# Kernel optimization log

Hardware: AMD Instinct MI355X
Metric: run time of the kernel (lower is better)

## Reference

```python
"""YOCO-style hybrid decoder trunk: HGRN2 self-decoder layer(s) followed by FoX
forgetting-attention cross-decoder layer(s). The cross-decoder layers share one K/V
(plus per-head forget-gate cumulative sums) computed from the residual stream after
the last HGRN2 layer. Each layer is a single mixer sub-layer with a Mamba-style SiLU
gate path, pre-RMSNorm with adaLN shift/scale/gate from a per-sequence condition c.

Inputs:  x (BATCH, SEQ, D_MODEL), c (BATCH, D_MODEL), stacked per-layer weights.
Output:  (BATCH, SEQ, D_MODEL).
"""
import jax, jax.numpy as jnp
from jax import lax

D_MODEL = 1024
BATCH = 8
SEQ = 4096
DEPTH = 2

EXPAND = 2
WIDTH = EXPAND * D_MODEL
HEAD_DIM = 128
A_HEADS = WIDTH // HEAD_DIM
B_HEADS = WIDTH // HEAD_DIM
N_A = DEPTH // 2
N_B = DEPTH - N_A
CHUNK = 64
Q_BLOCK = 128
EPS = 1e-6


def _rms(x, g):
    xf = x.astype(jnp.float32)
    y = xf * lax.rsqrt(jnp.mean(xf * xf, axis=-1, keepdims=True) + EPS)
    return (y * g.astype(jnp.float32)).astype(x.dtype)


def _ada(c, w, b):
    return jax.nn.silu(c) @ w + b


def _hgrn2(h, w_in, lb, onorm_g, w_out):
    """HGRN2: S_t = diag(f_t) S_{t-1} + (1-f_t)^T i_t, o_t = S_t^T q_t, chunkwise."""
    bsz, s, _ = h.shape
    f32 = jnp.float32
    q, fz, i, g = jnp.split(h @ w_in, 4, axis=-1)
    fz = fz.astype(f32)
    logf = jnp.log(lb + (1.0 - lb) * jax.nn.sigmoid(fz))
    k = (1.0 - lb) * jax.nn.sigmoid(-fz)

    def hc(t):
        return t.reshape(bsz, s // CHUNK, CHUNK, A_HEADS, HEAD_DIM).transpose(0, 3, 1, 2, 4)

    q, k, v, logf = hc(q.astype(f32)), hc(k), hc(i.astype(f32)), hc(logf)
    b = jnp.cumsum(logf, axis=3)
    b_last = b[:, :, :, -1:, :]
    q_dec = q * jnp.exp(b)
    k_in = k * jnp.exp(-b)
    k_st = k * jnp.exp(b_last - b)
    causal = jnp.tril(jnp.ones((CHUNK, CHUNK), dtype=bool))
    att = jnp.where(causal, jnp.einsum('bhnck,bhnsk->bhncs', q_dec, k_in), 0.0)
    o_intra = jnp.einsum('bhncs,bhnsv->bhncv', att, v)

    def step(state, xs):
        qd, ks, vv, dl = xs
        o = jnp.einsum('bhck,bhkv->bhcv', qd, state)
        state = dl[..., None] * state + jnp.einsum('bhck,bhcv->bhkv', ks, vv)
        return state, o

    xs = (jnp.moveaxis(q_dec, 2, 0), jnp.moveaxis(k_st, 2, 0), jnp.moveaxis(v, 2, 0),
          jnp.moveaxis(jnp.exp(b_last[:, :, :, 0, :]), 2, 0))
    s0 = jnp.zeros((bsz, A_HEADS, HEAD_DIM, HEAD_DIM), f32)
    _, o_inter = lax.scan(step, s0, xs)
    o = o_intra + jnp.moveaxis(o_inter, 0, 2)
    o = o.transpose(0, 2, 3, 1, 4).reshape(bsz, s, A_HEADS, HEAD_DIM)
    o = _rms(o, onorm_g.reshape(A_HEADS, HEAD_DIM)).reshape(bsz, s, WIDTH).astype(h.dtype)
    return (o * jax.nn.silu(g)) @ w_out


def _shared_kv(x, c, kv_mod_w, kv_mod_b, kv_norm_g, kv_w, kv_fb, k_norm_g):
    """Key-side quantities shared by every FoX layer: normed K, V, cumulative log forget F."""
    bsz, s, _ = x.shape
    shift, scale = jnp.split(_ada(c, kv_mod_w, kv_mod_b), 2, axis=-1)
    h = _rms(x, kv_norm_g) * (1.0 + scale[:, None]) + shift[:, None]
    proj = h @ kv_w
    k = proj[..., :WIDTH].reshape(bsz, s, B_HEADS, HEAD_DIM)
    v = proj[..., WIDTH:2 * WIDTH].reshape(bsz, s, B_HEADS, HEAD_DIM)
    fl = proj[..., 2 * WIDTH:] + kv_fb
    k = _rms(k, k_norm_g).transpose(0, 2, 1, 3)
    v = v.transpose(0, 2, 1, 3)
    F = jnp.cumsum(jax.nn.log_sigmoid(fl.astype(jnp.float32)), axis=1).transpose(0, 2, 1)
    return k, v, F


def _fox(h, w_in, q_norm_g, w_out, k, v, F):
    """Forgetting attention: logit[t,s] = q_t.k_s/sqrt(d) + F_t - F_s, causal, 128-query blocks."""
    bsz, s, _ = h.shape
    q, g = jnp.split(h @ w_in, 2, axis=-1)
    q = _rms(q.reshape(bsz, s, B_HEADS, HEAD_DIM), q_norm_g).transpose(0, 2, 1, 3)
    scale = HEAD_DIM ** -0.5
    outs = []
    for blk in range(s // Q_BLOCK):
        lo, hi = blk * Q_BLOCK, (blk + 1) * Q_BLOCK
        logits = (jnp.einsum('bhqd,bhkd->bhqk', q[:, :, lo:hi], k[:, :, :hi]).astype(jnp.float32) * scale
                  + (F[:, :, lo:hi, None] - F[:, :, None, :hi]))
        mask = (lo + jnp.arange(Q_BLOCK))[:, None] >= jnp.arange(hi)[None, :]
        p = jax.nn.softmax(jnp.where(mask, logits, -jnp.inf), axis=-1)
        outs.append(jnp.einsum('bhqk,bhkd->bhqd', p.astype(v.dtype), v[:, :, :hi]))
    o = jnp.concatenate(outs, axis=2).transpose(0, 2, 1, 3).reshape(bsz, s, WIDTH)
    return (o * jax.nn.silu(g)) @ w_out


def setup_inputs(seed: int = 0) -> dict:
    key = jax.random.key(seed)
    ks = jax.random.split(key, 20)
    n = jax.random.normal
    D, W = D_MODEL, WIDTH
    return {
        "x": n(ks[0], (BATCH, SEQ, D), jnp.float32),
        "c": n(ks[1], (BATCH, D), jnp.float32),
        "mod_w": n(ks[2], (DEPTH, D, 3 * D), jnp.float32) * (0.3 * D ** -0.5),
        "mod_b": n(ks[3], (DEPTH, 3 * D), jnp.float32) * 0.02,
        "norm_g": 1.0 + 0.02 * n(ks[4], (DEPTH, D), jnp.float32),
        "a_w_in": n(ks[5], (N_A, D, 4 * W), jnp.float32) * D ** -0.5,
        "a_lb_logits": 0.5 * n(ks[6], (N_A + 1, W), jnp.float32),
        "a_onorm_g": 1.0 + 0.02 * n(ks[7], (N_A, W), jnp.float32),
        "a_w_out": n(ks[8], (N_A, W, D), jnp.float32) * W ** -0.5,
        "kv_mod_w": n(ks[9], (D, 2 * D), jnp.float32) * (0.3 * D ** -0.5),
        "kv_mod_b": n(ks[10], (2 * D,), jnp.float32) * 0.02,
        "kv_norm_g": 1.0 + 0.02 * n(ks[11], (D,), jnp.float32),
        "kv_w": n(ks[12], (D, 2 * W + B_HEADS), jnp.float32) * D ** -0.5,
        "kv_fb": 2.0 + 0.5 * n(ks[13], (B_HEADS,), jnp.float32),
        "k_norm_g": 1.0 + 0.02 * n(ks[14], (HEAD_DIM,), jnp.float32),
        "b_w_in": n(ks[15], (N_B, D, 2 * W), jnp.float32) * D ** -0.5,
        "b_q_norm_g": 1.0 + 0.02 * n(ks[16], (N_B, HEAD_DIM), jnp.float32),
        "b_w_out": n(ks[17], (N_B, W, D), jnp.float32) * W ** -0.5,
    }


def reference(x, c, mod_w, mod_b, norm_g, a_w_in, a_lb_logits, a_onorm_g, a_w_out,
              kv_mod_w, kv_mod_b, kv_norm_g, kv_w, kv_fb, k_norm_g,
              b_w_in, b_q_norm_g, b_w_out):
    lb_all = jnp.cumsum(jax.nn.softmax(a_lb_logits.astype(jnp.float32), axis=0), axis=0)
    kv = None
    for l in range(DEPTH):
        shift, scale, gate = jnp.split(_ada(c, mod_w[l], mod_b[l]), 3, axis=-1)
        h = _rms(x, norm_g[l]) * (1.0 + scale[:, None]) + shift[:, None]
        if l < N_A:
            y = _hgrn2(h, a_w_in[l], lb_all[l], a_onorm_g[l], a_w_out[l])
        else:
            if l == N_A:
                kv = _shared_kv(x, c, kv_mod_w, kv_mod_b, kv_norm_g, kv_w, kv_fb, k_norm_g)
            j = l - N_A
            y = _fox(h, b_w_in[j], b_q_norm_g[j], b_w_out[j], *kv)
        x = x + gate[:, None] * y
    return x
```

## Files before the change

### kernel.hip

```cpp
#include <hip/hip_runtime.h>
#include <hip/hip_cooperative_groups.h>
#include <cstdio>
#include <cstdint>
namespace cg = cooperative_groups;

#define LAS __attribute__((address_space(3)))
typedef unsigned short bf16_t;
typedef short bf16x8 __attribute__((ext_vector_type(8)));
typedef short s16x4 __attribute__((ext_vector_type(4)));
typedef float f32x4 __attribute__((ext_vector_type(4)));
typedef float f32x16 __attribute__((ext_vector_type(16)));
typedef unsigned u32x4 __attribute__((ext_vector_type(4)));
typedef unsigned u32x2 __attribute__((ext_vector_type(2)));

constexpr int NB = 8, SEQ = 4096, DM = 1024, WD = 2048, NH = 16, HD = 128, BH = NB * NH, TOK = NB * SEQ;
constexpr float EPS = 1e-6f;
constexpr size_t MiB = 1u << 20;
constexpr size_t WS_R0 = 0, WS_R1 = 128 * MiB, WS_R2 = 256 * MiB, WS_XA = 384 * MiB;
constexpr size_t WS_W1 = 448 * MiB, WS_W2 = 464 * MiB, WS_W3KV = 468 * MiB, WS_W3Q = 476 * MiB, WS_W3G = 480 * MiB, WS_W4 = 484 * MiB;
constexpr size_t WS_SM = 488 * MiB;
constexpr size_t WS_MOD0 = WS_SM, WS_MOD1 = WS_SM + 98304, WS_KVMOD = WS_SM + 196608, WS_LB = WS_SM + 262144, WS_WFL = WS_SM + 270336;
constexpr size_t WS_LSG = WS_SM + 1 * MiB, WS_DL = WS_SM + 4 * MiB;
constexpr int LDS_BYTES = 147456;

// ... 463 lines not shown
    asm volatile("s_waitcnt lgkmcnt(0)" ::: "memory");
}

__device__ __forceinline__ void p0_prologue(const Args& a, char* lds, int wv) {
    const int tid = otid(wv), lane = tid & 63, wave = tid >> 6, G = gridDim.x;
    unsigned char* ws = a.ws;
    float* sc = (float*)lds;
    float* red = (float*)(lds + 32768);
    for (int i = tid; i < NB * DM; i += 512) sc[i] = silu_f(a.c[i]);
    __syncthreads();
    for (int cgp = blockIdx.x; cgp < 256; cgp += G) {
        const int n0 = cgp * 32; const float* Wm; const float* bias; float* outp; int ldn, nloc;
        if (n0 < 3072) { Wm = a.mod_w; bias = a.mod_b; outp = (float*)(ws + WS_MOD0); ldn = 3072; nloc = n0; }
        else if (n0 < 6144) { Wm = a.mod_w + (size_t)DM * 3072; bias = a.mod_b + 3072; outp = (float*)(ws + WS_MOD1); ldn = 3072; nloc = n0 - 3072; }
        else { Wm = a.kv_mod_w; bias = a.kv_mod_b; outp = (float*)(ws + WS_KVMOD); ldn = 2048; nloc = n0 - 6144; }
        const int col = lane & 31, ksub = wave * 2 + (lane >> 5);
        float accb[8];
#pragma unroll
        for (int b = 0; b < 8; ++b) accb[b] = 0.f;
#pragma unroll 8
        for (int kk = 0; kk < 64; ++kk) { const int k = ksub * 64 + kk; const float w = Wm[(size_t)k * ldn + nloc + col];
#pragma unroll
            for (int b = 0; b < 8; ++b) accb[b] = fmaf(sc[b * DM + k], w, accb[b]); }
#pragma unroll
        for (int b = 0; b < 8; ++b) red[(ksub * 8 + b) * 32 + col] = accb[b];
        __syncthreads();
        if (tid < 256) { const int b = tid >> 5, cc = tid & 31; float s = bias[nloc + cc];
#pragma unroll
            for (int j = 0; j < 16; ++j) s += red[(j * 8 + b) * 32 + cc];
            outp[(size_t)b * ldn + nloc + cc] = s; }
        __syncthreads();
    }
    const int gtid = blockIdx.x * 512 + tid, NT = G * 512;
    for (int j = gtid; j < WD; j += NT) ((float*)(ws + WS_LB))[j] = 1.f / (1.f + __expf(a.a_lb[WD + j] - a.a_lb[j]));
    for (int i = gtid; i < NH * DM; i += NT) { const int h = i >> 10, k = i & 1023; ((float*)(ws + WS_WFL))[i] = a.kv_w[(size_t)k * 4112 + 4096 + h]; }
    __syncthreads();
    float* scr = (float*)(lds + wave * 16384);
    const int gw = blockIdx.x * 8 + wave, NGW = G * 8;
    constexpr int I1 = 16 * 256, I2 = 32 * 32, I3 = 16 * 128, I4 = 16 * 128, I5 = 32 * 32, NIT = I1 + I2 + I3 + I4 + I5;
    for (int it = gw; it < NIT; it += NGW) {
        int r = it;
        if (r < I1) { transpose_item(a.a_w_in, 1024, 8192, 8192, (bf16_t*)(ws + WS_W1), scr, r, lane); continue; } r -= I1;
        if (r < I2) { transpose_item(a.a_w_out, 2048, 1024, 1024, (bf16_t*)(ws + WS_W2), scr, r, lane); continue; } r -= I2;
        if (r < I3) { transpose_item(a.kv_w, 1024, 4112, 4096, (bf16_t*)(ws + WS_W3KV), scr, r, lane); continue; } r -= I3;
        if (r < I4) { transpose_item(a.b_w_in, 1024, 4096, 4096, (bf16_t*)(ws + WS_W3Q), scr, r, lane); continue; } r -= I4;
        transpose_item(a.b_w_out, 2048, 1024, 1024, (bf16_t*)(ws + WS_W4), scr, r, lane);
    }
}

template <bool FL, bool DUAL>
__device__ __forceinline__ void norm_phase(const float* x, const float* g, const float* shiftp, const float* scalep, int mstride, bf16_t* outp,
                                           const float* g2, const float* shiftp2, const float* scalep2, int mstride2, bf16_t* outp2,
                                           const float* wfl_g, const float* fb, float* LS, char* lds, int wv) {
    const int tid = otid(wv), lane = tid & 63, wave = tid >> 6;
    float* wfl = (float*)lds;
    if (FL) { for (int i = tid; i < NH * DM / 4; i += 512) ((f32x4*)wfl)[i] = ((const f32x4*)wfl_g)[i]; __syncthreads(); }
    const int gw = blockIdx.x * 8 + wave, NGW = gridDim.x * 8, rpw = (((TOK + NGW - 1) / NGW) + 3) & ~3;
    int curb = -1; f32x4 al[4], be[4], al2[4], be2[4];
    for (int i0 = 0; i0 < rpw; i0 += 4) {
        const int m0 = gw * rpw + i0; if (m0 >= TOK) break;
        const int b = m0 >> 12;
        if (b != curb) { curb = b;
#pragma unroll
            for (int j = 0; j < 4; ++j) { const int col = 4 * lane + 256 * j; const f32x4 gg = *(const f32x4*)(g + col), sc = *(const f32x4*)(scalep + (size_t)b * mstride + col);
                al[j] = gg * (sc + 1.f); be[j] = *(const f32x4*)(shiftp + (size_t)b * mstride + col);
                if (DUAL) { const f32x4 gg2 = *(const f32x4*)(g2 + col), sc2 = *(const f32x4*)(scalep2 + (size_t)b * mstride2 + col);
                    al2[j] = gg2 * (sc2 + 1.f); be2[j] = *(const f32x4*)(shiftp2 + (size_t)b * mstride2 + col); } } }
        f32x4 v[4][4];
#pragma unroll
        for (int q = 0; q < 4; ++q) { const f32x4* xr = (const f32x4*)(x + (size_t)(m0 + q) * DM) + lane;
#pragma unroll
            for (int j = 0; j < 4; ++j) v[q][j] = xr[64 * j]; }
#pragma unroll
        for (int q = 0; q < 4; ++q) { float s2 = 0.f;
#pragma unroll
            for (int j = 0; j < 4; ++j) s2 += (v[q][j].x * v[q][j].x + v[q][j].y * v[q][j].y) + (v[q][j].z * v[q][j].z + v[q][j].w * v[q][j].w);
            const float rstd = __builtin_amdgcn_rsqf(wave_sum(s2) * (1.f / DM) + EPS);
            unsigned long long* o8 = (unsigned long long*)(outp + (size_t)(m0 + q) * DM) + lane;
            unsigned long long* o82 = (unsigned long long*)(outp2 + (size_t)(m0 + q) * DM) + lane;
#pragma unroll
            for (int j = 0; j < 4; ++j) { const f32x4 xh = v[q][j] * rstd;
                if (DUAL) { const f32x4 w2 = xh * al2[j] + be2[j];
                    o82[64 * j] = (unsigned long long)cvt_pk_bf16(w2.x, w2.y) | ((unsigned long long)cvt_pk_bf16(w2.z, w2.w) << 32); }
                v[q][j] = xh * al[j] + be[j];
                o8[64 * j] = (unsigned long long)cvt_pk_bf16(v[q][j].x, v[q][j].y) | ((unsigned long long)cvt_pk_bf16(v[q][j].z, v[q][j].w) << 32); } }
        if (FL) {
            float mine[4] = {0.f, 0.f, 0.f, 0.f};
#pragma unroll 2
            for (int h = 0; h < NH; ++h) { f32x4 w[4];
#pragma unroll
                for (int j = 0; j < 4; ++j) w[j] = *(const f32x4*)(wfl + h * DM + 4 * lane + 256 * j);
#pragma unroll
                for (int q = 0; q < 4; ++q) { float p = 0.f;
#pragma unroll
                    for (int j = 0; j < 4; ++j) p += (v[q][j].x * w[j].x + v[q][j].y * w[j].y) + (v[q][j].z * w[j].z + v[q][j].w * w[j].w);
                    p = wave_sum(p); if (lane == h) mine[q] = p; } }
            if (lane < NH) { const float fbv = fb[lane];
#pragma unroll
                for (int q = 0; q < 4; ++q) { const float z = mine[q] + fbv; const float ls = z < 0.f ? z - log1pf(__expf(z)) : -log1pf(__expf(-z));
                    LS[(size_t)(b * NH + lane) * SEQ + ((m0 + q) & (SEQ - 1))] = ls; } }
        }
    }
}

__device__ __forceinline__ void cumsum_phase(float* LS, int* JLO, const float* kg, const float* qg, char* lds, int wv) {
    const int tid = otid(wv), lane = tid & 63, wave = tid >> 6; float* wtot = (float*)lds; float* gl = (float*)(lds + 1024);
    float mk = fmaxf(fabsf(kg[lane]), fabsf(kg[lane + 64])), mq = fmaxf(fabsf(qg[lane]), fabsf(qg[lane + 64]));
#pragma unroll
    for (int o = 1; o < 64; o <<= 1) { mk = fmaxf(mk, __shfl_xor(mk, o)); mq = fmaxf(mq, __shfl_xor(mq, o)); }
    const float TH = (40.f + 2.f * (1.05f * 128.f * 1.4426950408889634f * 0.08838834764831845f * mk * mq)) / (1.4426950408889634f * 0.08838834764831845f);
    for (int bh = blockIdx.x; bh < BH; bh += gridDim.x) {
        float* p = LS + (size_t)bh * SEQ + tid * 8; f32x4 a = *(f32x4*)p, b = *(f32x4*)(p + 4);
        float v[8] = {a.x, a.y, a.z, a.w, b.x, b.y, b.z, b.w};
#pragma unroll
        for (int i = 1; i < 8; ++i) v[i] += v[i - 1];
        float run = v[7];
#pragma unroll
        for (int o = 1; o < 64; o <<= 1) { const float t = __shfl_up(run, o); if (lane >= o) run += t; }
        if (lane == 63) wtot[wave] = run;
        __syncthreads();
        float off = run - v[7];
        for (int w = 0; w < wave; ++w) off += wtot[w];
        const float k = -11.313708498984761f;
        a = (f32x4){(v[0] + off) * k, (v[1] + off) * k, (v[2] + off) * k, (v[3] + off) * k}; b = (f32x4){(v[4] + off) * k, (v[5] + off) * k, (v[6] + off) * k, (v[7] + off) * k};
        *(f32x4*)p = a; *(f32x4*)(p + 4) = b;
        *(f32x4*)(gl + tid * 8) = a; *(f32x4*)(gl + tid * 8 + 4) = b;
        __syncthreads();
#pragma unroll
        for (int rep = 0; rep < 2; ++rep) { const int qb = wave + 8 * rep, P0 = qb * 256;
            const bool skip = (64 * lane + 63 < P0) && (gl[P0] - gl[64 * lane + 63] > TH);
            const unsigned long long mask = __ballot(skip);
            if (lane == 0) JLO[bh * 16 + qb] = __popcll(mask); }
        __syncthreads();
    }
}

__device__ __forceinline__ void p4_scan(const Args& a, char* lds, int dry, int wv) {
    const int tid = otid(wv), lane = tid & 63, w = tid >> 6, r = lane & 15, gq = lane >> 4, vg = w & 3, kh = w >> 2;
    unsigned char* ws = a.ws;
    bf16_t* R0 = (bf16_t*)(ws + WS_R0); const bf16_t* R1 = (const bf16_t*)(ws + WS_R1); const bf16_t* R2 = (const bf16_t*)(ws + WS_R2);
    const float* LB = (const float*)(ws + WS_LB);
    constexpr int BUF = 45568, O_QD = 0, O_KT = 17408, O_AT = 35840, O_DL = 45056, O_XS = 2 * BUF, O_PART = O_XS + 32768, O_V = O_PART + 2048;
    typedef short v4i16_t __attribute__((ext_vector_type(4)));
    const LAS char* const vtr0 = (const LAS char*)(LAS unsigned char*)(lds) + O_V + (8 * gq + (r >> 2)) * 272 + (32 * vg + 4 * (r & 3)) * 2;
    const int pk0 = 4 * (tid & 31), prg = tid >> 5, pc0 = 4 * prg;
    bf16_t* const tf = (bf16_t*)(lds + O_V);
    for (int bh = blockIdx.x; bh < BH; bh += gridDim.x) {
        const int h = bh & 15;
        const f32x4 og0 = *(const f32x4*)(a.a_onorm_g + h * HD + 32 * vg + 4 * gq), og1 = *(const f32x4*)(a.a_onorm_g + h * HD + 32 * vg + 16 + 4 * gq);
        const f32x4 lbv4 = *(const f32x4*)(LB + h * HD + pk0), om4 = 1.f - lbv4;
        f32x4 st[4][2];
#pragma unroll
        for (int i = 0; i < 4; ++i) { st[i][0] = (f32x4){0.f, 0.f, 0.f, 0.f}; st[i][1] = (f32x4){0.f, 0.f, 0.f, 0.f}; }
        u32x4 sqA[2], sfA[2], svA[2], sqB[2], sfB[2], svB[2]; bf16x8 vb[2][2];
        char* const xs_own = lds + O_XS + w * 4096 + lane * 16; const char* const xs_par = lds + O_XS + (w ^ 4) * 4096 + lane * 16;
        { const u32x4 z = {0u, 0u, 0u, 0u};
#pragma unroll
          for (int f = 0; f < 4; ++f) *(u32x4*)(xs_own + f * 1024) = z; }
#define P4_LOAD(X, n_) do { const size_t blk_ = ((size_t)bh * SEQ + (size_t)(n_) * 64) * HD; \
            _Pragma("unroll") for (int rep = 0; rep < 2; ++rep) { const int i = tid + rep * 512; sq##X[rep] = *(const u32x4*)(R0 + blk_ + (size_t)i * 8); sf##X[rep] = *(const u32x4*)(R1 + blk_ + (size_t)i * 8); sv##X[rep] = *(const u32x4*)(R2 + blk_ + (size_t)i * 8); } } while (0)
#define P4_WRITE_RAW(X, bf_) do { char* B_ = lds + (bf_) * BUF; \
            _Pragma("unroll") for (int rep = 0; rep < 2; ++rep) { const int i = tid + rep * 512; *(u32x4*)(B_ + O_QD + (i >> 4) * 272 + (i & 15) * 16) = sq##X[rep]; *(u32x4*)(lds + O_V + (i >> 4) * 272 + (i & 15) * 16) = sf##X[rep]; } } while (0)
#define P4_WRITE_V(X) do { _Pragma("unroll") for (int rep = 0; rep < 2; ++rep) { const int i = tid + rep * 512; *(u32x4*)(lds + O_V + (i >> 4) * 272 + (i & 15) * 16) = sv##X[rep]; } } while (0)
#define P4_PREP(X, bf_) do { char* B_ = lds + (bf_) * BUF; bf16_t* tq = (bf16_t*)(B_ + O_QD); float* part2 = (float*)(B_ + O_AT); \
              \
            float ee[4][4]; f32x4 run = {1.f, 1.f, 1.f, 1.f}; \
            _Pragma("unroll") for (int i = 0; i < 4; ++i) { u32x2* pf = (u32x2*)(tf + (pc0 + i) * 136 + pk0); const u32x2 wz = *pf; \
                const f32x4 fz = {__uint_as_float(wz.x << 16), __uint_as_float(wz.x & 0xffff0000u), __uint_as_float(wz.y << 16), __uint_as_float(wz.y & 0xffff0000u)}; f32x4 kq; \
                _Pragma("unroll") for (int j = 0; j < 4; ++j) { const float sg = __builtin_amdgcn_rcpf(1.f + __expf(-fz[j])); const float f = lbv4[j] + om4[j] * sg; run[j] *= f; ee[i][j] = run[j]; kq[j] = 1.f - f; } \
                u32x2 wk; wk.x = cvt_pk_bf16(kq[0], kq[1]); wk.y = cvt_pk_bf16(kq[2], kq[3]); *pf = wk; } \
            *(f32x4*)(part2 + prg * 128 + pk0) = run; \
            __syncthreads(); \
            if (tid < 32) { f32x4 pa_ = {1.f, 1.f, 1.f, 1.f};     \
                _Pragma("unroll") for (int g = 0; g < 16; ++g) { f32x4* pp_ = (f32x4*)(part2 + g * 128 + 4 * tid); const f32x4 pg = *pp_; *pp_ = pa_; pa_ = pa_ * pg; } \
                *(f32x4*)(part2 + 16 * 128 + 4 * tid) = pa_; } \
            __syncthreads(); \
            const f32x4 offp = *(const f32x4*)(part2 + prg * 128 + pk0), totp = *(const f32x4*)(part2 + 16 * 128 + pk0); \
            float ks_[4][4]; \
            _Pragma("unroll") for (int i = 0; i < 4; ++i) { u32x2* pq = (u32x2*)(tq + (pc0 + i) * 136 + pk0); u32x2* pf = (u32x2*)(tf + (pc0 + i) * 136 + pk0); const u32x2 wq = *pq, wk = *pf; \
                const f32x4 qv = {__uint_as_float(wq.x << 16), __uint_as_float(wq.x & 0xffff0000u), __uint_as_float(wq.y << 16), __uint_as_float(wq.y & 0xffff0000u)}; \
                const f32x4 kv = {__uint_as_float(wk.x << 16), __uint_as_float(wk.x & 0xffff0000u), __uint_as_float(wk.y << 16), __uint_as_float(wk.y & 0xffff0000u)}; f32x4 qd, ki; \
                _Pragma("unroll") for (int j = 0; j < 4; ++j) { const float ea = offp[j] * ee[i][j]; const float ie = __builtin_amdgcn_rcpf(ea); qd[j] = qv[j] * ea; ki[j] = kv[j] * ie; ks_[j][i] = ki[j] * totp[j]; } \
                u32x2 o1, o2; o1.x = cvt_pk_bf16(qd[0], qd[1]); o1.y = cvt_pk_bf16(qd[2], qd[3]); o2.x = cvt_pk_bf16(ki[0], ki[1]); o2.y = cvt_pk_bf16(ki[2], ki[3]); *pq = o1; *pf = o2; } \
            _Pragma("unroll") for (int j = 0; j < 4; ++j) { u32x2 wk; wk.x = cvt_pk_bf16(ks_[j][0], ks_[j][1]); wk.y = cvt_pk_bf16(ks_[j][2], ks_[j][3]); *(u32x2*)(B_ + O_KT + (pk0 + j) * 144 + pc0 * 2) = wk; } \
            if (prg == 0) *(f32x4*)(B_ + O_DL + pk0 * 4) = totp; \
            __syncthreads(); \
            { const int mt = w >> 1, nt0 = (w & 1) * 2; f32x4 acc2[2] = {{0.f, 0.f, 0.f, 0.f}, {0.f, 0.f, 0.f, 0.f}}; \
              _Pragma("unroll") for (int ks = 0; ks < 4; ++ks) { const bf16x8 Aq = *(const bf16x8*)(tq + (16 * mt + r) * 136 + ks * 32 + gq * 8); \
                  _Pragma("unroll") for (int j = 0; j < 2; ++j) { const bf16x8 Bk = *(const bf16x8*)(tf + (16 * (nt0 + j) + r) * 136 + ks * 32 + gq * 8); \
                      acc2[j] = __builtin_amdgcn_mfma_f32_16x16x32_bf16(Bk, Aq, acc2[j], 0, 0, 0); } }     \
              char* ap = B_ + O_AT; \
              __syncthreads();     \
              _Pragma("unroll") for (int j = 0; j < 2; ++j) { const int c = 16 * mt + r, s0_ = 16 * (nt0 + j) + 4 * gq; \
                  u32x2 wa; wa.x = cvt_pk_bf16(s0_ <= c ? acc2[j][0] : 0.f, s0_ + 1 <= c ? acc2[j][1] : 0.f); wa.y = cvt_pk_bf16(s0_ + 2 <= c ? acc2[j][2] : 0.f, s0_ + 3 <= c ? acc2[j][3] : 0.f); \
                  *(u32x2*)(ap + c * 144 + s0_ * 2) = wa; } } \
            P4_WRITE_V(X); \
            __syncthreads(); } while (0)
#define P4_PACK(DST, ksl, vt) do { u32x4 bw_; bw_.x = cvt_pk_bf16(st[2 * (ksl)][vt][0], st[2 * (ksl)][vt][1]); bw_.y = cvt_pk_bf16(st[2 * (ksl)][vt][2], st[2 * (ksl)][vt][3]); \
            bw_.z = cvt_pk_bf16(st[2 * (ksl) + 1][vt][0], st[2 * (ksl) + 1][vt][1]); bw_.w = cvt_pk_bf16(st[2 * (ksl) + 1][vt][2], st[2 * (ksl) + 1][vt][3]); DST = bw_; } while (0)
#define P4_STEP(n_, CUR, X, Y) do { const char* B = lds + (CUR) * BUF; \
            _Pragma("unroll") for (int vt = 0; vt < 2; ++vt) _Pragma("unroll") for (int cs = 0; cs < 2; ++cs) { \
                const v4i16_t lo_ = __builtin_amdgcn_ds_read_tr16_b64_v4i16((LAS v4i16_t*)(vtr0 + cs * 32 * 272 + vt * 32)); \
                const v4i16_t hi_ = __builtin_amdgcn_ds_read_tr16_b64_v4i16((LAS v4i16_t*)(vtr0 + cs * 32 * 272 + vt * 32 + 4 * 272)); \
                vb[vt][cs] = (bf16x8){lo_[0], lo_[1], lo_[2], lo_[3], hi_[0], hi_[1], hi_[2], hi_[3]}; } \
            P4_LOAD(X, ((n_) + 2 < 64) ? (n_) + 2 : 63); \
            f32x4 oo[2][2]; \
            _Pragma("unroll") for (int ml = 0; ml < 2; ++ml) { oo[ml][0] = (f32x4){0.f, 0.f, 0.f, 0.f}; oo[ml][1] = (f32x4){0.f, 0.f, 0.f, 0.f}; \
                _Pragma("unroll") for (int ks = 0; ks < 2; ++ks) { const bf16x8 Bq = *(const bf16x8*)(B + O_AT + (32 * kh + 16 * ml + r) * 144 + ks * 64 + gq * 16); \
                    _Pragma("unroll") for (int vt = 0; vt < 2; ++vt) oo[ml][vt] = __builtin_amdgcn_mfma_f32_16x16x32_bf16(vb[vt][ks], Bq, oo[ml][vt], 0, 0, 0); } } \
            _Pragma("unroll") for (int hf = 0; hf < 2; ++hf) _Pragma("unroll") for (int ksl = 0; ksl < 2; ++ksl) { const int ksg = 2 * (hf == 0 ? kh : 1 - kh) + ksl; u32x4 sf_[2]; \
                _Pragma("unroll") for (int vt = 0; vt < 2; ++vt) sf_[vt] = *(const u32x4*)((hf == 0 ? (const char*)xs_own : xs_par) + (ksl * 2 + vt) * 1024); \
                _Pragma("unroll") for (int ml = 0; ml < 2; ++ml) { const char* qa = B + O_QD + (32 * kh + 16 * ml + r) * 272 + ksg * 64 + gq * 8; \
                    const u32x2 a0 = *(const u32x2*)qa, a1 = *(const u32x2*)(qa + 32); const u32x4 aw = {a0.x, a0.y, a1.x, a1.y}; \
                    _Pragma("unroll") for (int vt = 0; vt < 2; ++vt) oo[ml][vt] = __builtin_amdgcn_mfma_f32_16x16x32_bf16(__builtin_bit_cast(bf16x8, sf_[vt]), __builtin_bit_cast(bf16x8, aw), oo[ml][vt], 0, 0, 0); } } \
            float* part = (float*)(lds + O_PART) + (CUR) * 256; \
            _Pragma("unroll") for (int ml = 0; ml < 2; ++ml) { float s_ = 0.f; \
                _Pragma("unroll") for (int vt = 0; vt < 2; ++vt) s_ += (oo[ml][vt][0] * oo[ml][vt][0] + oo[ml][vt][1] * oo[ml][vt][1]) + (oo[ml][vt][2] * oo[ml][vt][2] + oo[ml][vt][3] * oo[ml][vt][3]); \
                s_ += __shfl_xor(s_, 16); s_ += __shfl_xor(s_, 32); if (gq == 0) part[(32 * kh + 16 * ml + r) * 4 + vg] = s_; } \
            _Pragma("unroll") for (int i = 0; i < 4; ++i) { const f32x4 dlv = *(const f32x4*)(B + O_DL + (64 * kh + 16 * i + 4 * gq) * 4); st[i][0] = st[i][0] * dlv; st[i][1] = st[i][1] * dlv; \
                _Pragma("unroll") for (int cs = 0; cs < 2; ++cs) { const bf16x8 A = *(const bf16x8*)(B + O_KT + (64 * kh + 16 * i + r) * 144 + cs * 64 + gq * 16); \
                    _Pragma("unroll") for (int vt = 0; vt < 2; ++vt) st[i][vt] = __builtin_amdgcn_mfma_f32_16x16x32_bf16(A, vb[vt][cs], st[i][vt], 0, 0, 0); } } \
            __syncthreads(); \
            _Pragma("unroll") for (int ksl = 0; ksl < 2; ++ksl) _Pragma("unroll") for (int vt = 0; vt < 2; ++vt) { u32x4 t_; P4_PACK(t_, ksl, vt); *(u32x4*)(xs_own + (ksl * 2 + vt) * 1024) = t_; } \
            P4_WRITE_RAW(Y, (CUR) ^ 1); \
            __syncthreads(); \
            { bf16_t* op = R0 + ((size_t)bh * SEQ + (size_t)(n_) * 64) * HD + 32 * vg + 4 * gq; \
              _Pragma("unroll") for (int ml = 0; ml < 2; ++ml) { const int c = 32 * kh + 16 * ml + r; const f32x4 p0 = *(const f32x4*)(part + c * 4); \
                const float rs = __builtin_amdgcn_rsqf(((p0.x + p0.y) + (p0.z + p0.w)) * (1.f / HD) + EPS); \
                const f32x4 ov0 = oo[ml][0] * og0 * rs, ov1 = oo[ml][1] * og1 * rs; u32x2 pk0, pk1; pk0.x = cvt_pk_bf16(ov0[0], ov0[1]); pk0.y = cvt_pk_bf16(ov0[2], ov0[3]); pk1.x = cvt_pk_bf16(ov1[0], ov1[1]); pk1.y = cvt_pk_bf16(ov1[2], ov1[3]); \
                if (!dry) { *(u32x2*)(op + (size_t)c * HD) = pk0; *(u32x2*)(op + (size_t)c * HD + 16) = pk1; } else asm volatile("" :: "v"(pk0), "v"(pk1)); } } \
            P4_PREP(Y, (CUR) ^ 1); } while (0)
        P4_LOAD(A, 0); P4_LOAD(B, 1); P4_WRITE_RAW(A, 0);
        __syncthreads();
        P4_PREP(A, 0);
        for (int n = 0; n < 64; n += 2) { P4_STEP(n, 0, A, B); P4_STEP(n + 1, 1, B, A); }
        __syncthreads();
#undef P4_LOAD
#undef P4_WRITE_RAW
#undef P4_WRITE_V
#undef P4_PREP
#undef P4_PACK
#undef P4_STEP
    }
}

#define XB_TMO      128
#define XB_XCNT(j)  (256  + 64 * (j))
#define XB_XSUB(j)  (1280 + 64 * (j))
#define XB_XGEN(j)  (2304 + 64 * (j))
#define XB_TOP      3328
#define XB_TOPGEN   3392
#define XCD_BAR_WORDS 3456
#define XB_SPIN_CAP (1u << 22)
__device__ __forceinline__ unsigned xb_ld(unsigned* p)              { return __hip_atomic_load(p, __ATOMIC_RELAXED, __HIP_MEMORY_SCOPE_AGENT); }
__device__ __forceinline__ unsigned xb_add(unsigned* p, unsigned v) { return __hip_atomic_fetch_add(p, v, __ATOMIC_RELAXED, __HIP_MEMORY_SCOPE_AGENT); }
__device__ __forceinline__ unsigned xb_xcc_id() { return (unsigned)__builtin_amdgcn_s_getreg((3 << 11) | 20) & 0xFu; }
#define XB_SPIN(cond, bar) do { unsigned _sp = 0; while (cond) { __builtin_amdgcn_s_sleep(1); \
    if ((++_sp & 255u) == 0u) { if (xb_ld(&(bar)[XB_TMO])) break; if (_sp > XB_SPIN_CAP) { atomicAdd(&(bar)[XB_TMO], 1u); break; } } } } while (0)
struct XcdBarrier { unsigned* bar; unsigned x; volatile LAS unsigned* st; };
__device__ __forceinline__ XcdBarrier xcd_barrier_post(unsigned* bar, volatile LAS unsigned* st) {
    XcdBarrier b; b.bar = bar; b.x = xb_xcc_id(); b.st = st;
    if (threadIdx.x == 0) (void)xb_add(&bar[XB_XCNT(b.x)], 1u);
    return b;
}
__device__ __forceinline__ void xcd_barrier_complete(unsigned* bar, unsigned x, unsigned& nloc, unsigned& nx) {
    const unsigned G = gridDim.x * gridDim.y * gridDim.z;
    unsigned sum, cnt, mine, sp = 0u;
    for (;;) {
        sum = 0u; cnt = 0u; mine = 0u;
#pragma unroll
        for (unsigned j = 0; j < 16; ++j) { const unsigned c = xb_ld(&bar[XB_XCNT(j)]); sum += c; cnt += (c > 0u) ? 1u : 0u; mine = (j == x) ? c : mine; }
        if (sum == G) break;
        __builtin_amdgcn_s_sleep(1);
        if ((++sp & 255u) == 0u) { if (xb_ld(&bar[XB_TMO])) break; if (sp > XB_SPIN_CAP) { atomicAdd(&bar[XB_TMO], 1u); break; } }
    }
    nloc = mine > 0u ? mine : 1u; nx = cnt > 0u ? cnt : 1u;
}
__device__ __forceinline__ void xcd_barrier(unsigned* bar_, volatile LAS unsigned* st_, int wv) {
    const int tid0 = otid(wv);
    asm volatile("" : "+s"(bar_));
    XcdBarrier b; b.bar = bar_; b.st = st_; b.x = 0;
    asm volatile("s_waitcnt vmcnt(0)" ::: "memory");
    __syncthreads();
    if (tid0 == 0) {
        unsigned* bar = b.bar; b.x = xb_xcc_id();
        __builtin_amdgcn_s_waitcnt(0);
        unsigned nloc = b.st[0], nx = b.st[1];
        if (nloc == 0u) { xcd_barrier_complete(bar, b.x, nloc, nx); b.st[0] = nloc; b.st[1] = nx; }
        const unsigned old = xb_add(&bar[XB_XSUB(b.x)], 1u);
        const unsigned gen = old / nloc;
        if (old + 1u == (gen + 1u) * nloc) {
            __builtin_amdgcn_fence(__ATOMIC_RELEASE, "agent");
            asm volatile("s_waitcnt vmcnt(0)" ::: "memory");
            const unsigned og = xb_add(&bar[XB_TOP], 1u);
            const unsigned tg = og / nx;
            if (og + 1u == (tg + 1u) * nx) xb_add(&bar[XB_TOPGEN], 1u);
            else XB_SPIN(xb_ld(&bar[XB_TOPGEN]) == tg, bar);
            __builtin_amdgcn_fence(__ATOMIC_ACQUIRE, "agent");
            xb_add(&bar[XB_XGEN(b.x)], 1u);
            asm volatile("s_waitcnt vmcnt(0)" ::: "memory");
        } else {
            XB_SPIN(xb_ld(&bar[XB_XGEN(b.x)]) == gen, bar);
            __builtin_amdgcn_fence(__ATOMIC_ACQUIRE, "agent");
            asm volatile("s_waitcnt vmcnt(0)" ::: "memory");
        }
    }
    __syncthreads();
}

__global__ void __launch_bounds__(512, 2) yoco_fwd(Args a) {
    extern __shared__ __attribute__((aligned(16))) unsigned char lds_raw[];
    char* lds = (char*)lds_raw; LAS unsigned char* ldsl = (LAS unsigned char*)lds_raw;
    cg::grid_group grid = cg::this_grid();
    const int wv = __builtin_amdgcn_readfirstlane((int)threadIdx.x >> 6);
    unsigned char* ws = a.ws;
    bf16_t* R0 = (bf16_t*)(ws + WS_R0); bf16_t* R1 = (bf16_t*)(ws + WS_R1); bf16_t* R2 = (bf16_t*)(ws + WS_R2);
    bf16_t* XA = (bf16_t*)(ws + WS_XA); bf16_t* H0 = (bf16_t*)a.out;
    const float* MOD0 = (const float*)(ws + WS_MOD0); const float* MOD1 = (const float*)(ws + WS_MOD1); const float* KVMOD = (const float*)(ws + WS_KVMOD);
    float* LSG = (float*)(ws + WS_LSG);
    const int G = gridDim.x, c = blockIdx.x;
    constexpr size_t TS = 64 * MiB;

    unsigned* barw = (unsigned*)(ws + WS_SM + 786432);
    volatile LAS unsigned* bst = (volatile LAS unsigned*)(ldsl + 143360);
    if (threadIdx.x == 0) { bst[0] = 0u; bst[1] = 0u; }
    if (a.one == 0) grid.sync();
    (void)xcd_barrier_post(barw, bst);
#define GSYNC() xcd_barrier((unsigned*)(a.ws + WS_SM + 786432), (volatile LAS unsigned*)(ldsl + 143360), wv)
    p0_prologue(a, lds, wv);
    GSYNC();
    norm_phase<false, false>(a.x, a.norm_g, MOD0, MOD0 + 1024, 3072, H0, nullptr, nullptr, nullptr, 0, nullptr, nullptr, nullptr, nullptr, lds, wv);
    GSYNC();
    { pg8::Gemm g{H0, (const bf16_t*)(ws + WS_W1), TOK, 6144, DM, 2048u, 256, (size_t)4096 * 2048}; pg8::StaticOrder S; S.init(TOK, 6144, G, c);
      pg8::EpiHead E{R0, TS}; pg8::gemm_phase(ldsl, g, S, E, wv);
    }
    GSYNC();
    p4_scan(a, lds, 0, wv);
    GSYNC();
    { pg8::Gemm g{H0, (const bf16_t*)(ws + WS_W1) + (size_t)6144 * DM, TOK, 2048, DM, 2048u, 256, (size_t)4096 * 2048}; pg8::StaticOrder S; S.init(TOK, 2048, G, c);
      pg8::EpiMulSilu E{R0}; pg8::gemm_phase(ldsl, g, S, E, wv); }
    GSYNC();
    { pg8::Gemm g{R0, (const bf16_t*)(ws + WS_W2), TOK, DM, WD, 256u, (size_t)SEQ * 256, (size_t)16 * SEQ * 256}; pg8::StaticOrder S; S.init(TOK, DM, G, c);
      pg8::EpiRes E{a.x, a.out, MOD0 + 2048}; pg8::gemm_phase(ldsl, g, S, E, wv);
    }
    GSYNC();
    norm_phase<true, true>(a.out, a.kv_norm_g, KVMOD, KVMOD + 1024, 2048, R0, a.norm_g + DM, MOD1, MOD1 + 1024, 3072, XA, (const float*)(ws + WS_WFL), a.kv_fb, LSG, lds, wv);
    GSYNC();
    cumsum_phase(LSG, (int*)(ws + WS_SM + 802816), a.k_norm_g, a.b_q_norm_g, lds, wv);
    { pg8::Gemm g{R0, (const bf16_t*)(ws + WS_W3KV), TOK, 4096, DM, 2048u, 256, (size_t)4096 * 2048}; pg8::StaticOrder S; S.init(TOK, 4096, G, c);
      pg8::EpiHeadNorm E{R1, TS, 1, a.k_norm_g, (LAS float*)(ldsl + 131072)}; pg8::gemm_phase(ldsl, g, S, E, wv);
    }
    GSYNC();
    { pg8::Gemm g{XA, (const bf16_t*)(ws + WS_W3Q), TOK, 2048, DM, 2048u, 256, (size_t)4096 * 2048}; pg8::StaticOrder S; S.init(TOK, 2048, G, c);
      pg8::EpiHeadNorm E{R0, TS, 1, a.b_q_norm_g, (LAS float*)(ldsl + 131072)}; pg8::gemm_phase(ldsl, g, S, E, wv); }
    GSYNC();
    att::phase(lds, R0, R1, R2, LSG, (const int*)(ws + WS_SM + 802816), R0, (bf16_t*)(ws + WS_SM + 716800), 2048, wv);
    GSYNC();
    { pg8::Gemm g{XA, (const bf16_t*)(ws + WS_W3G), TOK, 2048, DM, 2048u, 256, (size_t)4096 * 2048}; pg8::StaticOrder S; S.init(TOK, 2048, G, c);
      pg8::EpiMulSilu E{R0}; pg8::gemm_phase(ldsl, g, S, E, wv); }
    GSYNC();
    { pg8::Gemm g{R0, (const bf16_t*)(ws + WS_W4), TOK, DM, WD, 256u, (size_t)SEQ * 256, (size_t)16 * SEQ * 256}; pg8::StaticOrder S; S.init(TOK, DM, G, c);
      pg8::EpiRes E{a.out, a.out, MOD1 + 2048}; pg8::gemm_phase(ldsl, g, S, E, wv); }
}

extern "C" void kernel_launch(void* const* d_in, const int* in_sizes, int n_in, void* d_out, int out_size, void* d_ws, size_t ws_size, hipStream_t stream) {
    static int grid = 0;
    if (grid == 0) {
        int dev = 0, cus = 0, per_cu = 0;
        hipGetDevice(&dev); hipDeviceGetAttribute(&cus, hipDeviceAttributeMultiprocessorCount, dev);
        hipFuncSetAttribute((const void*)yoco_fwd, hipFuncAttributeMaxDynamicSharedMemorySize, LDS_BYTES);
        hipOccupancyMaxActiveBlocksPerMultiprocessor(&per_cu, (const void*)yoco_fwd, 512, LDS_BYTES);
        (void)hipGetLastError();
        if (cus <= 0) cus = 256;
        grid = cus;
        if (per_cu < 1) fprintf(stderr, "kernel_launch: occupancy query reports %d blocks/CU\n", per_cu);
        if (ws_size < 512 * MiB) fprintf(stderr, "kernel_launch: workspace too small (%zu)\n", ws_size);
    }
    if (hipMemsetAsync((char*)d_ws + WS_SM + 786432, 0, 16384, stream) != hipSuccess) fprintf(stderr, "kernel_launch: memset of barrier words failed\n");
    Args a{};
    const float** pp = (const float**)&a;
    for (int i = 0; i < 18; ++i) pp[i] = (const float*)d_in[i];
    a.out = (float*)d_out; a.ws = (unsigned char*)d_ws; a.one = 1;
    void* args[] = {&a};
    hipError_t e = hipLaunchCooperativeKernel((const void*)yoco_fwd, dim3(grid), dim3(512), args, LDS_BYTES, stream);
    if (e != hipSuccess) fprintf(stderr, "cooperative launch failed: %s (grid %d)\n", hipGetErrorString(e), grid);
}
```

Baseline: 2.082 ms.

## Load HGRN2 q/f chunk tiles directly into registers and fold raw LDS staging into prep

The chunk scan now loads the q and forget-gate tiles from global memory straight into the per-thread register layout used by the prep math, instead of staging the raw bf16 tiles through LDS and reading them back. The state pack into the exchange buffer moves inside the prep phase, right after its first barrier, which removes two barriers per chunk step. Prep now runs before the output store in each step. This cuts LDS traffic and synchronisation in the sequential scan, at the cost of narrower 8-byte global loads and more live registers.

Result: no change. 2.081 ms (-0.0%).

```diff
diff --git a/kernel.hip b/kernel.hip
--- a/kernel.hip
+++ b/kernel.hip
@@ -639,36 +639,40 @@
         f32x4 st[4][2];
 #pragma unroll
         for (int i = 0; i < 4; ++i) { st[i][0] = (f32x4){0.f, 0.f, 0.f, 0.f}; st[i][1] = (f32x4){0.f, 0.f, 0.f, 0.f}; }
-        u32x4 sqA[2], sfA[2], svA[2], sqB[2], sfB[2], svB[2]; bf16x8 vb[2][2];
+        u32x2 sqA[4], sfA[4], sqB[4], sfB[4]; u32x4 svA[2], svB[2]; bf16x8 vb[2][2];
         char* const xs_own = lds + O_XS + w * 4096 + lane * 16; const char* const xs_par = lds + O_XS + (w ^ 4) * 4096 + lane * 16;
         { const u32x4 z = {0u, 0u, 0u, 0u};
 #pragma unroll
           for (int f = 0; f < 4; ++f) *(u32x4*)(xs_own + f * 1024) = z; }
 #define P4_LOAD(X, n_) do { const size_t blk_ = ((size_t)bh * SEQ + (size_t)(n_) * 64) * HD; \
-            _Pragma("unroll") for (int rep = 0; rep < 2; ++rep) { const int i = tid + rep * 512; sq##X[rep] = *(const u32x4*)(R0 + blk_ + (size_t)i * 8); sf##X[rep] = *(const u32x4*)(R1 + blk_ + (size_t)i * 8); sv##X[rep] = *(const u32x4*)(R2 + blk_ + (size_t)i * 8); } } while (0)
-#define P4_WRITE_RAW(X, bf_) do { char* B_ = lds + (bf_) * BUF; \
-            _Pragma("unroll") for (int rep = 0; rep < 2; ++rep) { const int i = tid + rep * 512; *(u32x4*)(B_ + O_QD + (i >> 4) * 272 + (i & 15) * 16) = sq##X[rep]; *(u32x4*)(lds + O_V + (i >> 4) * 272 + (i & 15) * 16) = sf##X[rep]; } } while (0)
+            _Pragma("unroll") for (int i = 0; i < 4; ++i) { sq##X[i] = *(const u32x2*)(R0 + blk_ + (size_t)(pc0 + i) * HD + pk0); sf##X[i] = *(const u32x2*)(R1 + blk_ + (size_t)(pc0 + i) * HD + pk0); } \
+            _Pragma("unroll") for (int rep = 0; rep < 2; ++rep) { const int i = tid + rep * 512; sv##X[rep] = *(const u32x4*)(R2 + blk_ + (size_t)i * 8); } } while (0)
 #define P4_WRITE_V(X) do { _Pragma("unroll") for (int rep = 0; rep < 2; ++rep) { const int i = tid + rep * 512; *(u32x4*)(lds + O_V + (i >> 4) * 272 + (i & 15) * 16) = sv##X[rep]; } } while (0)
+#define P4_PACK(DST, ksl, vt) do { u32x4 bw_; bw_.x = cvt_pk_bf16(st[2 * (ksl)][vt][0], st[2 * (ksl)][vt][1]); bw_.y = cvt_pk_bf16(st[2 * (ksl)][vt][2], st[2 * (ksl)][vt][3]); \
+            bw_.z = cvt_pk_bf16(st[2 * (ksl) + 1][vt][0], st[2 * (ksl) + 1][vt][1]); bw_.w = cvt_pk_bf16(st[2 * (ksl) + 1][vt][2], st[2 * (ksl) + 1][vt][3]); DST = bw_; } while (0)
 #define P4_PREP(X, bf_) do { char* B_ = lds + (bf_) * BUF; bf16_t* tq = (bf16_t*)(B_ + O_QD); float* part2 = (float*)(B_ + O_AT); \
               \
-            float ee[4][4]; f32x4 run = {1.f, 1.f, 1.f, 1.f}; \
-            _Pragma("unroll") for (int i = 0; i < 4; ++i) { u32x2* pf = (u32x2*)(tf + (pc0 + i) * 136 + pk0); const u32x2 wz = *pf; \
-                const f32x4 fz = {__uint_as_float(wz.x << 16), __uint_as_float(wz.x & 0xffff0000u), __uint_as_float(wz.y << 16), __uint_as_float(wz.y & 0xffff0000u)}; f32x4 kq; \
-                _Pragma("unroll") for (int j = 0; j < 4; ++j) { const float sg = __builtin_amdgcn_rcpf(1.f + __expf(-fz[j])); const float f = lbv4[j] + om4[j] * sg; run[j] *= f; ee[i][j] = run[j]; kq[j] = 1.f - f; } \
-                u32x2 wk; wk.x = cvt_pk_bf16(kq[0], kq[1]); wk.y = cvt_pk_bf16(kq[2], kq[3]); *pf = wk; } \
+            float ee[4][4]; f32x4 kq_[4]; f32x4 run = {1.f, 1.f, 1.f, 1.f}; \
+            _Pragma("unroll") for (int i = 0; i < 4; ++i) { const u32x2 wz = sf##X[i]; \
+                const f32x4 fz = {__uint_as_float(wz.x << 16), __uint_as_float(wz.x & 0xffff0000u), __uint_as_float(wz.y << 16), __uint_as_float(wz.y & 0xffff0000u)}; \
+                _Pragma("unroll") for (int j = 0; j < 4; ++j) { const float sg = __builtin_amdgcn_rcpf(1.f + __expf(-fz[j])); const float f = lbv4[j] + om4[j] * sg; run[j] *= f; ee[i][j] = run[j]; kq_[i][j] = 1.f - f; } } \
             *(f32x4*)(part2 + prg * 128 + pk0) = run; \
             __syncthreads(); \
+            _Pragma("unroll") for (int ksl = 0; ksl < 2; ++ksl) _Pragma("unroll") for (int vt = 0; vt < 2; ++vt) { u32x4 t_; P4_PACK(t_, ksl, vt); *(u32x4*)(xs_own + (ksl * 2 + vt) * 1024) = t_; } \
             if (tid < 32) { f32x4 pa_ = {1.f, 1.f, 1.f, 1.f};     \
                 _Pragma("unroll") for (int g = 0; g < 16; ++g) { f32x4* pp_ = (f32x4*)(part2 + g * 128 + 4 * tid); const f32x4 pg = *pp_; *pp_ = pa_; pa_ = pa_ * pg; } \
                 *(f32x4*)(part2 + 16 * 128 + 4 * tid) = pa_; } \
             __syncthreads(); \
             const f32x4 offp = *(const f32x4*)(part2 + prg * 128 + pk0), totp = *(const f32x4*)(part2 + 16 * 128 + pk0); \
             float ks_[4][4]; \
-            _Pragma("unroll") for (int i = 0; i < 4; ++i) { u32x2* pq = (u32x2*)(tq + (pc0 + i) * 136 + pk0); u32x2* pf = (u32x2*)(tf + (pc0 + i) * 136 + pk0); const u32x2 wq = *pq, wk = *pf; \
-                const f32x4 qv = {__uint_as_float(wq.x << 16), __uint_as_float(wq.x & 0xffff0000u), __uint_as_float(wq.y << 16), __uint_as_float(wq.y & 0xffff0000u)}; \
-                const f32x4 kv = {__uint_as_float(wk.x << 16), __uint_as_float(wk.x & 0xffff0000u), __uint_as_float(wk.y << 16), __uint_as_float(wk.y & 0xffff0000u)}; f32x4 qd, ki; \
+            _Pragma("unroll") for (int i = 0; i < 4; ++i) { const u32x2 wq = sq##X[i]; \
+                const f32x4 qv = {__uint_as_float(wq.x << 16), __uint_as_float(wq.x & 0xffff0000u), __uint_as_float(wq.y << 16), __uint_as_float(wq.y & 0xffff0000u)}; f32x4 qd, ki; \
+                  \
+                const u32x2 wk = {cvt_pk_bf16(kq_[i][0], kq_[i][1]), cvt_pk_bf16(kq_[i][2], kq_[i][3])}; \
+                const f32x4 kv = {__uint_as_float(wk.x << 16), __uint_as_float(wk.x & 0xffff0000u), __uint_as_float(wk.y << 16), __uint_as_float(wk.y & 0xffff0000u)}; \
                 _Pragma("unroll") for (int j = 0; j < 4; ++j) { const float ea = offp[j] * ee[i][j]; const float ie = __builtin_amdgcn_rcpf(ea); qd[j] = qv[j] * ea; ki[j] = kv[j] * ie; ks_[j][i] = ki[j] * totp[j]; } \
-                u32x2 o1, o2; o1.x = cvt_pk_bf16(qd[0], qd[1]); o1.y = cvt_pk_bf16(qd[2], qd[3]); o2.x = cvt_pk_bf16(ki[0], ki[1]); o2.y = cvt_pk_bf16(ki[2], ki[3]); *pq = o1; *pf = o2; } \
+                u32x2 o1, o2; o1.x = cvt_pk_bf16(qd[0], qd[1]); o1.y = cvt_pk_bf16(qd[2], qd[3]); o2.x = cvt_pk_bf16(ki[0], ki[1]); o2.y = cvt_pk_bf16(ki[2], ki[3]); \
+                *(u32x2*)(tq + (pc0 + i) * 136 + pk0) = o1; *(u32x2*)(tf + (pc0 + i) * 136 + pk0) = o2; } \
             _Pragma("unroll") for (int j = 0; j < 4; ++j) { u32x2 wk; wk.x = cvt_pk_bf16(ks_[j][0], ks_[j][1]); wk.y = cvt_pk_bf16(ks_[j][2], ks_[j][3]); *(u32x2*)(B_ + O_KT + (pk0 + j) * 144 + pc0 * 2) = wk; } \
             if (prg == 0) *(f32x4*)(B_ + O_DL + pk0 * 4) = totp; \
             __syncthreads(); \
@@ -683,8 +687,6 @@
                   *(u32x2*)(ap + c * 144 + s0_ * 2) = wa; } } \
             P4_WRITE_V(X); \
             __syncthreads(); } while (0)
-#define P4_PACK(DST, ksl, vt) do { u32x4 bw_; bw_.x = cvt_pk_bf16(st[2 * (ksl)][vt][0], st[2 * (ksl)][vt][1]); bw_.y = cvt_pk_bf16(st[2 * (ksl)][vt][2], st[2 * (ksl)][vt][3]); \
-            bw_.z = cvt_pk_bf16(st[2 * (ksl) + 1][vt][0], st[2 * (ksl) + 1][vt][1]); bw_.w = cvt_pk_bf16(st[2 * (ksl) + 1][vt][2], st[2 * (ksl) + 1][vt][3]); DST = bw_; } while (0)
 #define P4_STEP(n_, CUR, X, Y) do { const char* B = lds + (CUR) * BUF; \
             _Pragma("unroll") for (int vt = 0; vt < 2; ++vt) _Pragma("unroll") for (int cs = 0; cs < 2; ++cs) { \
                 const v4i16_t lo_ = __builtin_amdgcn_ds_read_tr16_b64_v4i16((LAS v4i16_t*)(vtr0 + cs * 32 * 272 + vt * 32)); \
@@ -707,23 +709,18 @@
             _Pragma("unroll") for (int i = 0; i < 4; ++i) { const f32x4 dlv = *(const f32x4*)(B + O_DL + (64 * kh + 16 * i + 4 * gq) * 4); st[i][0] = st[i][0] * dlv; st[i][1] = st[i][1] * dlv; \
                 _Pragma("unroll") for (int cs = 0; cs < 2; ++cs) { const bf16x8 A = *(const bf16x8*)(B + O_KT + (64 * kh + 16 * i + r) * 144 + cs * 64 + gq * 16); \
                     _Pragma("unroll") for (int vt = 0; vt < 2; ++vt) st[i][vt] = __builtin_amdgcn_mfma_f32_16x16x32_bf16(A, vb[vt][cs], st[i][vt], 0, 0, 0); } } \
-            __syncthreads(); \
-            _Pragma("unroll") for (int ksl = 0; ksl < 2; ++ksl) _Pragma("unroll") for (int vt = 0; vt < 2; ++vt) { u32x4 t_; P4_PACK(t_, ksl, vt); *(u32x4*)(xs_own + (ksl * 2 + vt) * 1024) = t_; } \
-            P4_WRITE_RAW(Y, (CUR) ^ 1); \
-            __syncthreads(); \
+            P4_PREP(Y, (CUR) ^ 1); \
             { bf16_t* op = R0 + ((size_t)bh * SEQ + (size_t)(n_) * 64) * HD + 32 * vg + 4 * gq; \
               _Pragma("unroll") for (int ml = 0; ml < 2; ++ml) { const int c = 32 * kh + 16 * ml + r; const f32x4 p0 = *(const f32x4*)(part + c * 4); \
                 const float rs = __builtin_amdgcn_rsqf(((p0.x + p0.y) + (p0.z + p0.w)) * (1.f / HD) + EPS); \
                 const f32x4 ov0 = oo[ml][0] * og0 * rs, ov1 = oo[ml][1] * og1 * rs; u32x2 pk0, pk1; pk0.x = cvt_pk_bf16(ov0[0], ov0[1]); pk0.y = cvt_pk_bf16(ov0[2], ov0[3]); pk1.x = cvt_pk_bf16(ov1[0], ov1[1]); pk1.y = cvt_pk_bf16(ov1[2], ov1[3]); \
-                if (!dry) { *(u32x2*)(op + (size_t)c * HD) = pk0; *(u32x2*)(op + (size_t)c * HD + 16) = pk1; } else asm volatile("" :: "v"(pk0), "v"(pk1)); } } \
-            P4_PREP(Y, (CUR) ^ 1); } while (0)
-        P4_LOAD(A, 0); P4_LOAD(B, 1); P4_WRITE_RAW(A, 0);
+                if (!dry) { *(u32x2*)(op + (size_t)c * HD) = pk0; *(u32x2*)(op + (size_t)c * HD + 16) = pk1; } else asm volatile("" :: "v"(pk0), "v"(pk1)); } } } while (0)
+        P4_LOAD(A, 0); P4_LOAD(B, 1);
         __syncthreads();
         P4_PREP(A, 0);
         for (int n = 0; n < 64; n += 2) { P4_STEP(n, 0, A, B); P4_STEP(n + 1, 1, B, A); }
         __syncthreads();
 #undef P4_LOAD
-#undef P4_WRITE_RAW
 #undef P4_WRITE_V
 #undef P4_PREP
 #undef P4_PACK
```
